# Kernel optimization log

Hardware: AMD Instinct MI355X
Metric: run time of the kernel (lower is better)

The kernel has to match this reference:

```python
"""Hybrid decoder block with parallel head groups (Hymba-style integration).

One layer, with every token mixer applied causally:
  adaLN(c) -> RMSNorm + shift/scale -> ONE combined input projection whose columns are
  partitioned between two head groups:
    group A (512 wide): HGRN2 gated linear recurrence with state expansion (4 heads,
             key/state dim 128, value dim 128), computed chunkwise, then per-head
             RMSNorm with a swish output gate
    group B (512 wide): Conformer convolution module (GLU -> causal depthwise conv
             of width 31 -> per-position group LayerNorm over 8 channel groups -> swish)
  -> concatenation over head groups -> ONE output projection -> adaLN gate -> residual add
  -> RMSNorm + shift/scale -> ConvGLU FFN (up-projection -> causal depthwise conv of
     width 3 on the gate branch -> GELU -> product with value branch -> down-projection)
  -> adaLN gate -> residual add
  -> final RMSNorm.
Inputs: x (BATCH, SEQ, D_MODEL), c (BATCH, D_MODEL), and the parameters below.
Output: (BATCH, SEQ, D_MODEL).
"""
import jax, jax.numpy as jnp
from jax import lax

D_MODEL = 1024
BATCH = 16
SEQ = 2048
DEPTH = 1

D_MIX = D_MODEL
HG_WIDTH = D_MIX // 2
CV_WIDTH = D_MIX - HG_WIDTH
HG_HEAD_K = 128
HG_HEADS = HG_WIDTH // HG_HEAD_K
HG_HEAD_V = HG_WIDTH // HG_HEADS
CHUNK = 64
CV_KERNEL = 31
CV_GROUPS = 8
FFN_KERNEL = 3
D_FF = 2752
N_MOD = 6
EPS = 1e-6
IN_COLS = 4 * HG_WIDTH + 2 * CV_WIDTH


def rms_norm(x, g):
    x32 = x.astype(jnp.float32)
    y = x32 * lax.rsqrt(jnp.mean(x32 * x32, axis=-1, keepdims=True) + EPS)
    return (y * g.astype(jnp.float32)).astype(x.dtype)


def causal_dwconv(u, w, b):
    kw = w.shape[0]
    y = lax.conv_general_dilated(
        u, w[:, None, :].astype(u.dtype), window_strides=(1,),
        padding=[(kw - 1, 0)], dimension_numbers=("NWC", "WIO", "NWC"),
        feature_group_count=u.shape[-1])
    return y + b.astype(u.dtype)


def hgrn2_recurrence(q, f_logit, i, lb):
    """q, f_logit: (B,T,H,K); i: (B,T,H,V); lb: (H,K) lower bound in (0,1).
    f_t = lb + (1-lb) sigmoid(f_logit_t); S_t = diag(f_t) S_{t-1} + (1-f_t) outer i_t;
    o_t = S_t^T q_t. Chunkwise: exact intra-chunk part plus carried inter-chunk state."""
    B, T, H, K = q.shape
    V = i.shape[-1]
    n = T // CHUNK
    q32 = q.astype(jnp.float32)
    lb32 = lb.astype(jnp.float32)
    f = lb32 + (1.0 - lb32) * jax.nn.sigmoid(f_logit.astype(jnp.float32))
    logf = jnp.log(f)
    k32 = 1.0 - f
    v32 = i.astype(jnp.float32)

    def to_chunks(a):
        return a.reshape(B, n, CHUNK, H, a.shape[-1]).transpose(1, 0, 3, 2, 4)

    mask = jnp.tril(jnp.ones((CHUNK, CHUNK), dtype=bool))[:, :, None]

    def step(S, inp):
        qc, kc, vc, gc = inp
        b = jnp.cumsum(gc, axis=2)
        o_inter = jnp.einsum('bhtk,bhkv->bhtv', qc * jnp.exp(b), S)
        diff = b[:, :, :, None, :] - b[:, :, None, :, :]
        decay = jnp.exp(jnp.where(mask, diff, -jnp.inf))
        A = jnp.einsum('bhtk,bhsk,bhtsk->bhts', qc, kc, decay)
        o = o_inter + jnp.einsum('bhts,bhsv->bhtv', A, vc)
        b_last = b[:, :, -1:, :]
        S_new = (jnp.exp(b_last[:, :, 0, :])[..., None] * S
                 + jnp.einsum('bhsk,bhsv->bhkv', kc * jnp.exp(b_last - b), vc))
        return S_new, o

    S0 = jnp.zeros((B, H, K, V), jnp.float32)
    _, o = lax.scan(step, S0, (to_chunks(q32), to_chunks(k32), to_chunks(v32), to_chunks(logf)))
    return o.transpose(1, 0, 3, 2, 4).reshape(B, T, H, V)


def setup_inputs(seed: int = 0) -> dict:
    key = jax.random.key(seed)
    ks = jax.random.split(key, 20)
    f32 = jnp.float32
    nrm = lambda k, s, sc: jax.random.normal(k, s, f32) * sc
    return {
        "x": nrm(ks[0], (BATCH, SEQ, D_MODEL), 1.0),
        "c": nrm(ks[1], (BATCH, D_MODEL), 1.0),
        "lb_table": 1.0 + nrm(ks[2], (DEPTH + 1, HG_WIDTH), 0.1),
        "w_ada": nrm(ks[3], (DEPTH, D_MODEL, N_MOD * D_MODEL), D_MODEL ** -0.5),
        "b_ada": nrm(ks[4], (DEPTH, N_MOD * D_MODEL), 0.01),
        "norm1_g": 1.0 + nrm(ks[5], (DEPTH, D_MODEL), 0.02),
        "w_in": nrm(ks[6], (DEPTH, D_MODEL, IN_COLS), D_MODEL ** -0.5),
        "hgrn_norm_g": 1.0 + nrm(ks[7], (DEPTH, HG_HEAD_V), 0.02),
        "conv_w": nrm(ks[8], (DEPTH, CV_KERNEL, CV_WIDTH), CV_KERNEL ** -0.5),
        "conv_b": nrm(ks[9], (DEPTH, CV_WIDTH), 0.01),
        "conv_norm_g": 1.0 + nrm(ks[10], (DEPTH, CV_WIDTH), 0.02),
        "conv_norm_b": nrm(ks[11], (DEPTH, CV_WIDTH), 0.01),
        "w_out": nrm(ks[12], (DEPTH, D_MIX, D_MODEL), D_MIX ** -0.5),
        "norm2_g": 1.0 + nrm(ks[13], (DEPTH, D_MODEL), 0.02),
        "w_gu": nrm(ks[14], (DEPTH, D_MODEL, 2 * D_FF), D_MODEL ** -0.5),
        "ffn_conv_w": nrm(ks[15], (DEPTH, FFN_KERNEL, D_FF), FFN_KERNEL ** -0.5),
        "ffn_conv_b": nrm(ks[16], (DEPTH, D_FF), 0.01),
        "w_down": nrm(ks[17], (DEPTH, D_FF, D_MODEL), D_FF ** -0.5),
        "final_norm_g": 1.0 + nrm(ks[18], (D_MODEL,), 0.02),
    }


def reference(x, c, lb_table, w_ada, b_ada, norm1_g, w_in, hgrn_norm_g, conv_w, conv_b,
              conv_norm_g, conv_norm_b, w_out, norm2_g, w_gu, ffn_conv_w, ffn_conv_b,
              w_down, final_norm_g):
    B, T, _ = x.shape
    dt = x.dtype
    lb_all = jnp.cumsum(jax.nn.softmax(lb_table.astype(jnp.float32), axis=0), axis=0)
    c_act = jax.nn.silu(c)
    h = x
    for l in range(DEPTH):
        mod = (c_act @ w_ada[l] + b_ada[l]).astype(dt)
        sh1, sc1, g1, sh2, sc2, g2 = [m[:, None, :] for m in jnp.split(mod, N_MOD, axis=-1)]

        u = rms_norm(h, norm1_g[l]) * (1 + sc1) + sh1
        z = u @ w_in[l]
        zq, zf, zi, zg, za, zb = jnp.split(z, 6, axis=-1)
        hs = lambda a: a.reshape(B, T, HG_HEADS, HG_HEAD_K)
        lb = lb_all[l].reshape(HG_HEADS, HG_HEAD_K)
        o = hgrn2_recurrence(hs(zq), hs(zf), zi.reshape(B, T, HG_HEADS, HG_HEAD_V), lb)
        o = o * lax.rsqrt(jnp.mean(o * o, axis=-1, keepdims=True) + EPS)
        o = o * hgrn_norm_g[l].astype(jnp.float32)
        o = o.reshape(B, T, HG_WIDTH).astype(dt) * jax.nn.silu(zg)
        v = za * jax.nn.sigmoid(zb)
        v = causal_dwconv(v, conv_w[l], conv_b[l])
        v32 = v.astype(jnp.float32).reshape(B, T, CV_GROUPS, CV_WIDTH // CV_GROUPS)
        mu = jnp.mean(v32, axis=-1, keepdims=True)
        var = jnp.mean(jnp.square(v32 - mu), axis=-1, keepdims=True)
        v32 = ((v32 - mu) * lax.rsqrt(var + EPS)).reshape(B, T, CV_WIDTH)
        v = (v32 * conv_norm_g[l] + conv_norm_b[l]).astype(dt)
        v = jax.nn.silu(v)
        mix = jnp.concatenate([o, v], axis=-1) @ w_out[l]
        h = h + g1 * mix

        u = rms_norm(h, norm2_g[l]) * (1 + sc2) + sh2
        gate, val = jnp.split(u @ w_gu[l], 2, axis=-1)
        gate = causal_dwconv(gate, ffn_conv_w[l], ffn_conv_b[l])
        y = (jax.nn.gelu(gate, approximate=False) * val) @ w_down[l]
        h = h + g2 * y
    return rms_norm(h, final_norm_g)
```

## Files before the change

kernel.hip:

```cpp
#include <hip/hip_runtime.h>
#include <hip/hip_cooperative_groups.h>
#include <cstdio>
#include <cstdint>
namespace cg = cooperative_groups;
namespace pg8 {
#define PG8_LAS __attribute__((address_space(3)))
typedef unsigned short bf16_t;
typedef short bf16x8 __attribute__((ext_vector_type(8)));
typedef float f32x4 __attribute__((ext_vector_type(4)));
typedef unsigned u32x4 __attribute__((ext_vector_type(4)));
constexpr int BM = 256, BK = 64, HALF = 128, HTB = HALF * BK * 2  , STAGE_BYTES = 8 * HTB, NXCD = 8, WGM = 8;

__host__ __device__ __forceinline__ int lds_byte(int r, int c) { const int st = (r >> 4) * 2 + (c >> 5), rr = r & 15, cc = c & 31, ob = rr * 64 + cc * 2; return st * 1024 + (ob ^ (((ob >> 9) & 1) << 5)); }
__host__ __device__ __forceinline__ void stage_rc(int b, int& R, int& C) { const int st = b / 1024, sb = b % 1024, swz = sb ^ (((sb >> 9) & 1) << 5); R = (st >> 1) * 16 + swz / 64; C = (st & 1) * 32 + (swz % 64) / 2; }
__host__ __device__ __forceinline__ int perm32(int rho) { const int n = rho >> 4, i = rho & 15; return 8 * (i >> 2) + 4 * n + (i & 3); }

struct Unit { int pm, pn; };
struct Gemm { const bf16_t* A; const bf16_t* Bt; int M, N, K; };

struct StaticOrder {
    int nM, nN, nwg, G, c;
    __host__ __device__ void init(int M, int N, int G_, int c_) { nM = M / BM; nN = N / BM; nwg = nM * nN; G = G_; c = c_; }
    __host__ __device__ bool next(int i, Unit& u) const {
        const long L = (long)i * G + c; if (L >= nwg) return false;
        int wgid = (int)L; { const int q = nwg / NXCD, r = nwg % NXCD, xcd = wgid % NXCD, off = wgid / NXCD; wgid = (xcd < r ? xcd * (q + 1) : r * (q + 1) + (xcd - r) * q) + off; }
        const int nig = WGM * nN, gid = wgid / nig, fm = gid * WGM, gsz = (nM - fm) < WGM ? (nM - fm) : WGM;
        u.pm = fm + ((wgid % nig) % gsz); u.pn = (wgid % nig) / gsz; return true;
    }
    __device__ __forceinline__ void a_ready(const Unit&) const {}
    __device__ __forceinline__ void done(const Unit&) const {}
};

__device__ __forceinline__ unsigned cvt_pk_bf16(float lo, float hi) { unsigned r; asm volatile("v_cvt_pk_bf16_f32 %0, %1, %2" : "=v"(r) : "v"(lo), "v"(hi)); return r; }
typedef float f32x2 __attribute__((ext_vector_type(2)));
__device__ __forceinline__ f32x2 gelu_pk(f32x2 v) {
    const f32x2 av = __builtin_elementwise_abs(v), d = av * 0.2316418882f + 1.0f;
    f32x2 t; t.x = __builtin_amdgcn_rcpf(d.x); t.y = __builtin_amdgcn_rcpf(d.y);
    f32x2 q = t * 0.5307027145f + (-0.7265760135f); q = q * t + 0.7107068705f; q = q * t + (-0.142248368f); q = q * t + 0.127414796f; q = q * t;
    const f32x2 s = (v * v) * (-0.72134752044f);
    f32x2 e; e.x = __builtin_amdgcn_exp2f(s.x); e.y = __builtin_amdgcn_exp2f(s.y);
    const f32x2 m = v * (q * e), r = v - m;
    f32x2 o; o.x = v.x < 0.f ? m.x : r.x; o.y = v.y < 0.f ? m.y : r.y; return o;
}
__device__ __forceinline__ float sigm(float x) { return 1.0f / (1.0f + __expf(-x)); }
__device__ __forceinline__ u32x4 pack8(const f32x4 v0, const f32x4 v1) { u32x4 w; w.x = cvt_pk_bf16(v0[0], v0[1]); w.y = cvt_pk_bf16(v0[2], v0[3]); w.z = cvt_pk_bf16(v1[0], v1[1]); w.w = cvt_pk_bf16(v1[2], v1[3]); return w; }

struct EpiPlain {
    static constexpr bool PERM = true, AFTER_DRAIN = false;
    bf16_t* O; int ldc;
    __device__ __forceinline__ void operator()(const f32x4 (&acc)[2][2][4][2], const Unit& u, int wr, int wc, int fr, int fq) const {
        const int row0 = u.pm * BM + wr * 64 + fr, col0 = u.pn * BM + wc * 32 + 8 * fq;
#pragma unroll
        for (int ai = 0; ai < 2; ++ai)
#pragma unroll
            for (int m = 0; m < 4; ++m) { bf16_t* rowp = O + (size_t)(row0 + ai * HALF + m * 16) * ldc + col0;
#pragma unroll
                for (int bj = 0; bj < 2; ++bj) *(u32x4*)(rowp + bj * HALF) = pack8(acc[ai][bj][m][0], acc[ai][bj][m][1]); }
    }
};

struct EpiIn {
    static constexpr bool PERM = true, AFTER_DRAIN = false;
    unsigned char* base0; const float* lbt; const float* hng;
    __device__ __forceinline__ void operator()(const f32x4 (&acc)[2][2][4][2], const Unit& u, int wr, int wc, int fr, int fq) const {
        const int row0 = u.pm * BM + wr * 64 + fr; const int sec = u.pn >> 1;
        if (sec == 0 || sec == 2 || sec == 3) {
            bf16_t* base = (bf16_t*)(base0 + (size_t)(sec == 0 ? 0 : sec - 1) * (32u << 20));
            const int col0 = (u.pn & 1) * BM + wc * 32 + 8 * fq;
            f32x4 n0 = {1.f, 1.f, 1.f, 1.f}, n1 = n0;
            if (sec == 3) { n0 = *(const f32x4*)(hng + wc * 32 + 8 * fq); n1 = *(const f32x4*)(hng + wc * 32 + 8 * fq + 4); }
#pragma unroll
            for (int ai = 0; ai < 2; ++ai)
#pragma unroll
                for (int m = 0; m < 4; ++m) { bf16_t* rowp = base + (size_t)(row0 + ai * HALF + m * 16) * 512 + col0;
#pragma unroll
                    for (int bj = 0; bj < 2; ++bj) { f32x4 v0 = acc[ai][bj][m][0], v1 = acc[ai][bj][m][1];
                        if (sec == 3) {
#pragma unroll
                            for (int e = 0; e < 4; ++e) { v0[e] = v0[e] * sigm(v0[e]) * n0[e]; v1[e] = v1[e] * sigm(v1[e]) * n1[e]; } }
                        *(u32x4*)(rowp + bj * HALF) = pack8(v0, v1); } }
        } else if (sec == 1) {
            const int col0 = (u.pn & 1) * BM + wc * 32 + 8 * fq;
            f32x4 lb[2][2];
#pragma unroll
            for (int bj = 0; bj < 2; ++bj)
#pragma unroll
                for (int n = 0; n < 2; ++n) { const f32x4 t0 = *(const f32x4*)(lbt + col0 + bj * HALF + 4 * n), t1 = *(const f32x4*)(lbt + 512 + col0 + bj * HALF + 4 * n);
#pragma unroll
                    for (int e = 0; e < 4; ++e) lb[bj][n][e] = 1.0f / (1.0f + __expf(t1[e] - t0[e])); }
#pragma unroll
            for (int ai = 0; ai < 2; ++ai)
#pragma unroll
                for (int m = 0; m < 4; ++m) { float* rowp = (float*)(base0 + (size_t)(128u << 20)) + (size_t)(row0 + ai * HALF + m * 16) * 512 + col0;
#pragma unroll
                    for (int bj = 0; bj < 2; ++bj)
#pragma unroll
                        for (int n = 0; n < 2; ++n) { f32x4 v = acc[ai][bj][m][n], o;
#pragma unroll
                            for (int e = 0; e < 4; ++e) o[e] = __logf(lb[bj][n][e] + (1.0f - lb[bj][n][e]) * sigm(v[e]));
                            *(f32x4*)(rowp + bj * HALF + 4 * n) = o; } }
        } else {
            const int col0 = (u.pn - 8) * HALF + wc * 32 + 8 * fq;
#pragma unroll
            for (int ai = 0; ai < 2; ++ai)
#pragma unroll
                for (int m = 0; m < 4; ++m) { f32x4 o[2];
#pragma unroll
                    for (int n = 0; n < 2; ++n)
#pragma unroll
                        for (int e = 0; e < 4; ++e) o[n][e] = acc[ai][0][m][n][e] * sigm(acc[ai][1][m][n][e]);
                    *(u32x4*)((bf16_t*)(base0 + (size_t)(96u << 20)) + (size_t)(row0 + ai * HALF + m * 16) * 512 + col0) = pack8(o[0], o[1]); }
        }
    }
};

struct EpiRes {
    static constexpr bool PERM = true, AFTER_DRAIN = false;
    const float* base; float* out; const float* gate;
    __device__ __forceinline__ void operator()(const f32x4 (&acc)[2][2][4][2], const Unit& u, int wr, int wc, int fr, int fq) const {
        const int row0 = u.pm * BM + wr * 64 + fr, col0 = u.pn * BM + wc * 32 + 8 * fq;
        const float* gp = gate + (size_t)((u.pm * BM) >> 11) * 6144 + col0;
        f32x4 gv[2][2];
#pragma unroll
        for (int bj = 0; bj < 2; ++bj)
#pragma unroll
            for (int n = 0; n < 2; ++n) gv[bj][n] = *(const f32x4*)(gp + bj * HALF + 4 * n);
#pragma unroll
        for (int ai = 0; ai < 2; ++ai)
#pragma unroll
            for (int m = 0; m < 4; ++m) { const size_t off = (size_t)(row0 + ai * HALF + m * 16) * 1024 + col0;
#pragma unroll
                for (int bj = 0; bj < 2; ++bj)
#pragma unroll
                    for (int n = 0; n < 2; ++n) { const f32x4 b = *(const f32x4*)(base + off + bj * HALF + 4 * n);
                        *(f32x4*)(out + off + bj * HALF + 4 * n) = b + gv[bj][n] * acc[ai][bj][m][n]; } }
    }
};
__device__ __forceinline__ float dpp_ror1(float v) { return __int_as_float(__builtin_amdgcn_update_dpp(0, __float_as_int(v), 0x121, 0xF, 0xF, false)); }
__device__ __forceinline__ float dpp_ror2(float v) { return __int_as_float(__builtin_amdgcn_update_dpp(0, __float_as_int(v), 0x122, 0xF, 0xF, false)); }
struct EpiGU {
    static constexpr bool PERM = true, AFTER_DRAIN = false;
    bf16_t* ACT; float* SIDE; const float* fcw; const float* fcb;
    __device__ __forceinline__ void operator()(const f32x4 (&acc)[2][2][4][2], const Unit& u, int wr, int wc, int fr, int fq) const {
        const int jb = u.pn * HALF + wc * 32 + 8 * fq;
        f32x4 w0[2], w1[2], w2[2], bb[2];
#pragma unroll
        for (int n = 0; n < 2; ++n) {
            if (jb < 2752) { w0[n] = *(const f32x4*)(fcw + jb + 4 * n); w1[n] = *(const f32x4*)(fcw + 2752 + jb + 4 * n); w2[n] = *(const f32x4*)(fcw + 2 * 2752 + jb + 4 * n); bb[n] = *(const f32x4*)(fcb + jb + 4 * n); }
            else { w0[n] = (f32x4){0.f, 0.f, 0.f, 0.f}; w1[n] = w0[n]; w2[n] = w0[n]; bb[n] = w0[n]; } }
#pragma unroll
        for (int ai = 0; ai < 2; ++ai) {
            const int strip = 4 * u.pm + 2 * ai + wr;
#pragma unroll
            for (int m = 0; m < 4; ++m) {
                const size_t row = (size_t)(u.pm * BM + ai * HALF + wr * 64 + m * 16 + fr);
// ... 155 lines not shown
#endif

#define LAS __attribute__((address_space(3)))
typedef unsigned short bf16;
typedef unsigned v4u __attribute__((ext_vector_type(4)));
typedef unsigned v2u __attribute__((ext_vector_type(2)));
typedef float f32x4 __attribute__((ext_vector_type(4)));
typedef float f32x2 __attribute__((ext_vector_type(2)));
typedef float f32x16 __attribute__((ext_vector_type(16)));
typedef short bf16x8 __attribute__((ext_vector_type(8)));
#define LDS_WAIT() asm volatile("s_waitcnt lgkmcnt(0)" ::: "memory")
using pg8::cvt_pk_bf16;
using pg8::sigm;
__device__ __forceinline__ float bflo(unsigned u) { return __uint_as_float(u << 16); }
__device__ __forceinline__ float bfhi(unsigned u) { return __uint_as_float(u & 0xffff0000u); }
__device__ __forceinline__ float wave_sum(float v) {
#pragma unroll
    for (int o = 1; o < 64; o <<= 1) v += __shfl_xor(v, o);
    return v;
}

__device__ __forceinline__ void tr_item(const float* W, int ldw, int srcK, int sn0, bf16* WT, int Kd, int dn0, int k0, LAS float* scr, int lane) {
    const bool zero = (sn0 < 0) || (k0 >= srcK);
    if (!zero) {
#pragma unroll 8
        for (int i = 0; i < 32; ++i) { const int kk = 2 * i + (lane >> 5); scr[kk * 33 + (lane & 31)] = W[(size_t)(k0 + kk) * ldw + sn0 + (lane & 31)]; }
    }
    LDS_WAIT(); asm volatile("" ::: "memory");
    const int c = lane & 7;
#pragma unroll
    for (int j = 0; j < 4; ++j) { const int n = (lane >> 3) + 8 * j; const LAS float* s = scr + (8 * c) * 33 + n;
        v4u o = (v4u){0u, 0u, 0u, 0u};
        if (!zero) { o.x = cvt_pk_bf16(s[0 * 33], s[1 * 33]); o.y = cvt_pk_bf16(s[2 * 33], s[3 * 33]); o.z = cvt_pk_bf16(s[4 * 33], s[5 * 33]); o.w = cvt_pk_bf16(s[6 * 33], s[7 * 33]); }
        *(v4u*)(WT + (size_t)(dn0 + n) * Kd + k0 + 8 * c) = o; }
    LDS_WAIT(); asm volatile("" ::: "memory");
}

#define XB_TMO      128
#define XB_XCNT(j)  (256  + 64 * (j))
#define XB_XSUB(j)  (1280 + 64 * (j))
#define XB_XGEN(j)  (2304 + 64 * (j))
#define XB_TOP      3328
#define XB_TOPGEN   3392
#define XCD_BAR_WORDS 3456
#define XB_SPIN_CAP (1u << 18)

__device__ __forceinline__ unsigned xb_ld(unsigned* p)              { return __hip_atomic_load(p, __ATOMIC_RELAXED, __HIP_MEMORY_SCOPE_AGENT); }
__device__ __forceinline__ unsigned xb_add(unsigned* p, unsigned v) { return __hip_atomic_fetch_add(p, v, __ATOMIC_RELAXED, __HIP_MEMORY_SCOPE_AGENT); }
__device__ __forceinline__ unsigned xb_xcc_id() { return (unsigned)__builtin_amdgcn_s_getreg((3 << 11) | 20) & 0xFu; }
#define XB_SPIN(cond, bar) do { unsigned _sp = 0; while (cond) { __builtin_amdgcn_s_sleep(1); \
    if ((++_sp & 255u) == 0u) { if (xb_ld(&(bar)[XB_TMO])) break; if (_sp > XB_SPIN_CAP) { atomicAdd(&(bar)[XB_TMO], 1u); break; } } } } while (0)

struct XcdBarrier {
    unsigned* bar; unsigned x;
    volatile LAS unsigned* st;
};

__device__ __forceinline__ XcdBarrier xcd_barrier_post(unsigned* bar, volatile LAS unsigned* st) {
    XcdBarrier b; b.bar = bar; b.x = xb_xcc_id(); b.st = st;
    if (threadIdx.x == 0) (void)xb_add(&bar[XB_XCNT(b.x)], 1u);
    return b;
}
__device__ __forceinline__ void xcd_barrier_complete(unsigned* bar, unsigned x, unsigned& nloc, unsigned& nx) {
    const unsigned G = gridDim.x * gridDim.y * gridDim.z;
    unsigned sum, cnt, mine, sp = 0u;
    for (;;) {
        sum = 0u; cnt = 0u; mine = 0u;
#pragma unroll
        for (unsigned j = 0; j < 16; ++j) { const unsigned c = xb_ld(&bar[XB_XCNT(j)]); sum += c; cnt += (c > 0u) ? 1u : 0u; mine = (j == x) ? c : mine; }
        if (sum == G) break;
        __builtin_amdgcn_s_sleep(1);
        if ((++sp & 255u) == 0u) { if (xb_ld(&bar[XB_TMO])) break; if (sp > XB_SPIN_CAP) { atomicAdd(&bar[XB_TMO], 1u); break; } }
    }
    nloc = mine > 0u ? mine : 1u; nx = cnt > 0u ? cnt : 1u;
}

__device__ __forceinline__ void xcd_barrier(const XcdBarrier& b) {
    asm volatile("s_waitcnt vmcnt(0)" ::: "memory");
    __syncthreads();
    if (threadIdx.x == 0) {
        unsigned* bar = b.bar;
        __builtin_amdgcn_s_waitcnt(0);
        unsigned nloc = b.st[0], nx = b.st[1];
        if (nloc == 0u) { xcd_barrier_complete(bar, b.x, nloc, nx); b.st[0] = nloc; b.st[1] = nx; }
        const unsigned old = xb_add(&bar[XB_XSUB(b.x)], 1u);
        const unsigned gen = old / nloc;
        if (old + 1u == (gen + 1u) * nloc) {
            __builtin_amdgcn_fence(__ATOMIC_RELEASE, "agent");
            asm volatile("s_waitcnt vmcnt(0)" ::: "memory");
            const unsigned og = xb_add(&bar[XB_TOP], 1u);
            const unsigned tg = og / nx;
            if (og + 1u == (tg + 1u) * nx) xb_add(&bar[XB_TOPGEN], 1u);
            else XB_SPIN(xb_ld(&bar[XB_TOPGEN]) == tg, bar);
            __builtin_amdgcn_fence(__ATOMIC_ACQUIRE, "agent");
            xb_add(&bar[XB_XGEN(b.x)], 1u);
            asm volatile("s_waitcnt vmcnt(0)" ::: "memory");
        } else {
            XB_SPIN(xb_ld(&bar[XB_XGEN(b.x)]) == gen, bar);
            __builtin_amdgcn_fence(__ATOMIC_ACQUIRE, "agent");
            asm volatile("s_waitcnt vmcnt(0)" ::: "memory");
        }
    }
    __syncthreads();
}

struct Ptrs {
    const float *x, *c, *lbt, *w_ada, *b_ada, *n1g, *w_in, *hng, *cw, *cb, *cng, *cnb, *w_out, *n2g, *w_gu, *fcw, *fcb, *w_dn, *fng;
    float* out; unsigned char* ws;
};

__device__ __forceinline__ void p0_prologue(const Ptrs& P, LAS unsigned char* lds, int tid, int G) {
    const int wave = __builtin_amdgcn_readfirstlane(tid >> 6), lane = tid & 63;
    LAS float* cs = (LAS float*)(lds + 131072);
    float* modp = (float*)(P.ws + WS_MODP);
    for (int bi = blockIdx.x; bi < 192; bi += G) {
        const int kc = bi / 12, j = (bi % 12) * 512 + tid;
        __syncthreads();
        for (int e = tid; e < 1024; e += NT) { const int kk = e >> 4, b = e & 15; const float cv = P.c[b * D + kc * 64 + kk]; cs[kk * 16 + b] = cv * sigm(cv); }
        __syncthreads();
        f32x4 a0 = {0.f, 0.f, 0.f, 0.f}, a1 = a0, a2 = a0, a3 = a0;
        const float* wp = P.w_ada + (size_t)(kc * 64) * NMOD + j;
#pragma unroll 8
        for (int kk = 0; kk < 64; ++kk) { const float w = wp[(size_t)kk * NMOD]; const LAS f32x4* c4 = (const LAS f32x4*)(cs + kk * 16);
            a0 += c4[0] * w; a1 += c4[1] * w; a2 += c4[2] * w; a3 += c4[3] * w; }
        float* o = modp + (size_t)(kc * 16) * NMOD + j;
#pragma unroll
        for (int e = 0; e < 4; ++e) { o[(size_t)(e) * NMOD] = a0[e]; o[(size_t)(4 + e) * NMOD] = a1[e]; o[(size_t)(8 + e) * NMOD] = a2[e]; o[(size_t)(12 + e) * NMOD] = a3[e]; }
    }
    __syncthreads();
    LAS float* scr = (LAS float*)(lds + wave * 16384);
    const int gw = blockIdx.x * NWAVES + wave, NGW = G * NWAVES;
    constexpr int I_IN = 16 * (NIN / 32), I_OUT = 16 * (D / 32), I_GU = 16 * (NGU / 32), I_DN = (DFFP / 64) * (D / 32);
    bf16* WIN = (bf16*)(P.ws + WS_WIN); bf16* WOUT = (bf16*)(P.ws + WS_WOUT); bf16* WGU = (bf16*)(P.ws + WS_WGU); bf16* WDN = (bf16*)(P.ws + WS_WDN);
    for (int it = gw; it < I_IN + I_OUT + I_GU + I_DN; it += NGW) {
        int r = it;
        if (r < I_IN) { const int nb = r % (NIN / 32), kb = r / (NIN / 32), dn0 = nb * 32; int sn0 = dn0;
            if (dn0 >= 2048) { const int q = dn0 - 2048, j = q >> 8, rr = q & 255; sn0 = rr < 128 ? 2048 + 128 * j + rr : 2560 + 128 * j + (rr - 128); }
// ... 145 lines not shown
    using namespace hg;
    const int w = __builtin_amdgcn_readfirstlane(tid >> 6), lane = tid & 63, l31 = lane & 31, hi = lane >> 5;
    const int bt = w & 1, bv = w >> 1, k0 = 2 * lane;
    HgCtx X;
    X.w = w; X.l31 = l31; X.hi = hi;
    X.qe_w = QE_OFF + ((8 * w) * RS + k0) * 2; X.ket_w = KET_OFF + (k0 * RT + 8 * w) * 2; X.v_w = V_OFF + ((tid >> 4) * RS + (tid & 15) * 8) * 2;
    X.laneA = (l31 * RS + 8 * hi) * 2; X.laneB = (l31 * RT + 8 * hi) * 2;
    X.a_rd_ke_u = KE_OFF + (32 * (w & 1)) * RS * 2; X.a_rd_qe_u = QE_OFF + (32 * (w >> 1)) * RS * 2; X.o_rd_qe_u = QE_OFF + (32 * bt) * RS * 2; X.o_rd_sb_u = SB_OFF + (32 * bv) * RS * 2;
    X.a_rd_u = A_OFF + (32 * bt) * RT * 2; X.ket_rd_u = KET_OFF + (64 * (w & 1)) * RT * 2;
    X.v_rd = V_OFF + ((8 * hi) * RS + 32 * bv + l31) * 2;
    X.a_wr = A_OFF + ((32 * (w >> 1) + l31) * RT + 32 * (w & 1) + 4 * hi) * 2; X.sb_wr = SB_OFF + ((32 * bv + l31) * RS + 64 * (w & 1) + 4 * hi) * 2;
    X.ebl_rd = EBL_OFF + (64 * (w & 1) + 4 * hi) * 4; X.ss_wr = SS_OFF + (bv * 64 + 32 * bt + l31) * 4; X.ss_rd = SS_OFF + (32 * bt + l31) * 4; X.tot_rd = TOT_OFF + k0 * 4;
    OPQ(X.qe_w); OPQ(X.ket_w); OPQ(X.v_w); OPQ(X.laneA); OPQ(X.laneB); OPQ(X.v_rd); OPQ(X.a_wr); OPQ(X.sb_wr); OPQ(X.ebl_rd); OPQ(X.ss_wr); OPQ(X.ss_rd); OPQ(X.tot_rd);
    __syncthreads();
    for (int e = tid; e < 128 * RS * 2 / 16; e += NT) LDSW(v4u, SB_OFF + e * 16) = (v4u){0u, 0u, 0u, 0u};
    f32x16 S0, S1;
#pragma unroll
    for (int r = 0; r < 16; ++r) { S0[r] = 0.f; S1[r] = 0.f; }
    const size_t rowb = (size_t)b * SEQ;
    X.lfp = LOGF + (rowb + 8 * w) * 512 + 128 * h; X.lf_o = k0 * 4;
    X.qp = Q + (rowb + 8 * w) * 512 + 128 * h; X.q_o = k0 * 2;
    X.vp = I + rowb * 512 + 128 * h; X.v_o = ((tid >> 4) * 512 + (tid & 15) * 8) * 2;
    X.gp = G + (rowb + 32 * bt) * 512 + 128 * h + 32 * bv; X.g_o = (l31 * 512 + 4 * hi) * 2;
    X.op = MIX + (rowb + 32 * bt) * 1024 + 128 * h + 32 * bv; X.o_o = (l31 * 1024 + 4 * hi) * 2;
    OPQ(X.lf_o); OPQ(X.q_o); OPQ(X.v_o); OPQ(X.g_o); OPQ(X.o_o);

    f32x2 lfA[8], lfB[8]; unsigned qqA[8], qqB[8]; v4u vvA[2], vvB[2];
#pragma unroll
    for (int i = 0; i < 8; ++i) { lfA[i] = *(const f32x2*)((const char*)(X.lfp + (size_t)i * 512) + X.lf_o); qqA[i] = *(const unsigned*)((const char*)(X.qp + (size_t)i * 512) + X.q_o);
                                  lfB[i] = *(const f32x2*)((const char*)(X.lfp + (size_t)(64 + i) * 512) + X.lf_o); qqB[i] = *(const unsigned*)((const char*)(X.qp + (size_t)(64 + i) * 512) + X.q_o); }
#pragma unroll
    for (int j = 0; j < 2; ++j) { vvA[j] = *(const v4u*)((const char*)(X.vp + (size_t)(32 * j) * 512) + X.v_o); vvB[j] = *(const v4u*)((const char*)(X.vp + (size_t)(64 + 32 * j) * 512) + X.v_o); }
    v2u ggA[4], ggB[4];
#pragma unroll
    for (int j = 0; j < 4; ++j) { ggA[j] = *(const v2u*)((const char*)(X.gp + 8 * j) + X.g_o); ggB[j] = ggA[j]; }
    { float t0 = 0.f, t1 = 0.f;
#pragma unroll
      for (int i = 0; i < 8; ++i) { t0 += lfA[i].x; t1 += lfA[i].y; }
      LDSW(f32x2, X.tot_rd + w * 512) = (f32x2){t0, t1}; }
    __syncthreads();
#pragma unroll 1
    for (int c = 0; c < SEQ / 64; c += 2) {
        hg_chunk(lds, X, c, lfA, qqA, vvA, lfB, ggA, ggB, S0, S1);
        hg_chunk(lds, X, c + 1, lfB, qqB, vvB, lfA, ggB, ggA, S0, S1);
    }
}

#define DPP_ADD(v, ctrl) v += __int_as_float(__builtin_amdgcn_update_dpp(0, __float_as_int(v), ctrl, 0xF, 0xF, false))
__device__ __forceinline__ float wave_sum_dpp(float v) {
    DPP_ADD(v, 0xB1); DPP_ADD(v, 0x4E); DPP_ADD(v, 0x141); DPP_ADD(v, 0x140);
    const int iv = __float_as_int(v);
    return (__int_as_float(__builtin_amdgcn_readlane(iv, 0)) + __int_as_float(__builtin_amdgcn_readlane(iv, 16))) + (__int_as_float(__builtin_amdgcn_readlane(iv, 32)) + __int_as_float(__builtin_amdgcn_readlane(iv, 48)));
}
__device__ __forceinline__ void conv_unit(int unit, const bf16* VG, const float* cw, const float* cb, const float* cng, const float* cnb, bf16* MIX, int lane) {
    const int tr = unit & 15, g = (unit >> 4) & 7, b = unit >> 7;
    const int c = 64 * g + lane, t0 = 128 * tr;
    float wt[31];
#pragma unroll
    for (int j = 0; j < 31; ++j) wt[j] = cw[j * 512 + c];
    const float bias = cb[c], gam = cng[c], bet = cnb[c];
    const bf16* vp = VG + (size_t)b * SEQ * 512 + c;
    bf16* op = MIX + (size_t)b * SEQ * 1024 + 512 + c;
    float win[38]; bf16 nxt[8];
#pragma unroll
    for (int i = 0; i < 30; ++i) { const int t = t0 - 30 + i; win[i] = t >= 0 ? bflo((unsigned)vp[(size_t)t * 512]) : 0.f; }
#pragma unroll
    for (int i = 0; i < 8; ++i) nxt[i] = vp[(size_t)(t0 + i) * 512];
#pragma unroll 1
    for (int blk = 0; blk < 16; ++blk) {
        const int tb = t0 + 8 * blk;
#pragma unroll
        for (int i = 0; i < 8; ++i) win[30 + i] = bflo((unsigned)nxt[i]);
        if (blk + 1 < 16) {
#pragma unroll
            for (int i = 0; i < 8; ++i) nxt[i] = vp[(size_t)(tb + 8 + i) * 512];
        }
        float y[8], s1[8], s2[8];
#pragma unroll
        for (int o = 0; o < 8; ++o) { float a = bias;
#pragma unroll
            for (int j = 0; j < 31; ++j) a += wt[j] * win[o + j];
            y[o] = a; }
#pragma unroll
        for (int o = 0; o < 8; ++o) { s1[o] = wave_sum_dpp(y[o]); s2[o] = wave_sum_dpp(y[o] * y[o]); }
#pragma unroll
        for (int o = 0; o < 8; ++o) {
            const float mean = s1[o] * (1.f / 64.f), var = fmaxf(s2[o] * (1.f / 64.f) - mean * mean, 0.f);
            const float yn = (y[o] - mean) * rsqrtf(var + EPS) * gam + bet, r = yn * sigm(yn);
            op[(size_t)(tb + o) * 1024] = (bf16)(cvt_pk_bf16(r, 0.f) & 0xffffu);
        }
#pragma unroll
        for (int i = 0; i < 30; ++i) win[i] = win[i + 8];
    }
}

__device__ __forceinline__ void ffn_fixup(const float* SIDE, bf16* ACT, const float* fcw, const float* fcb, int tid, int G) {
    constexpr int NCO = DFFP / 8, NITEMS = (M / 64) * 2 * NCO;
    for (int it = blockIdx.x * NT + tid; it < NITEMS; it += G * NT) {
        const int co = it % NCO, sr = it / NCO, r = sr & 1, st = sr >> 1, j0 = 8 * co;
        bf16* ap = ACT + (size_t)(64 * st + r) * DFFP + j0;
        if (j0 >= DFF) { *(v4u*)ap = (v4u){0u, 0u, 0u, 0u}; continue; }
        const bool first = (st & 31) == 0;
        const float* s0 = SIDE + (size_t)(st * 6) * DFFP + j0; const float* sp = SIDE + (size_t)((first ? st : st - 1) * 6) * DFFP + j0;
        float o[8];
#pragma unroll
        for (int h4 = 0; h4 < 2; ++h4) {
            const f32x4 g0 = *(const f32x4*)(s0 + (size_t)r * DFFP + 4 * h4), vl = *(const f32x4*)(s0 + (size_t)(4 + r) * DFFP + 4 * h4);
            f32x4 g1, g2; const f32x4 z = {0.f, 0.f, 0.f, 0.f};
            const f32x4 t62 = first ? z : *(const f32x4*)(sp + (size_t)2 * DFFP + 4 * h4), t63 = first ? z : *(const f32x4*)(sp + (size_t)3 * DFFP + 4 * h4);
            if (r == 0) { g1 = t63; g2 = t62; } else { g1 = *(const f32x4*)(s0 + 4 * h4); g2 = t63; }
            const f32x4 w0 = *(const f32x4*)(fcw + j0 + 4 * h4), w1 = *(const f32x4*)(fcw + DFF + j0 + 4 * h4), w2 = *(const f32x4*)(fcw + 2 * DFF + j0 + 4 * h4), bb = *(const f32x4*)(fcb + j0 + 4 * h4);
#pragma unroll
            for (int e = 0; e < 4; ++e) { const float y = w0[e] * g2[e] + w1[e] * g1[e] + w2[e] * g0[e] + bb[e]; o[4 * h4 + e] = 0.5f * y * (1.f + erff(y * 0.70710678118f)) * vl[e]; }
        }
        v4u pk; pk.x = cvt_pk_bf16(o[0], o[1]); pk.y = cvt_pk_bf16(o[2], o[3]); pk.z = cvt_pk_bf16(o[4], o[5]); pk.w = cvt_pk_bf16(o[6], o[7]);
        *(v4u*)ap = pk;
    }
}

struct Args { const float* in[19]; float* out; unsigned char* ws; int ph_lo, ph_hi; };
#define PHASE_IDS() int tid = threadIdx.x; asm volatile("" : "+v"(tid)); const int lane = tid & 63, wave = __builtin_amdgcn_readfirstlane(tid >> 6); (void)lane; (void)wave; \
    unsigned char* ws = args.ws; asm volatile("" : "+s"(ws))
__global__ void __launch_bounds__(NT, 2) fwd_mega(Args args) {
    extern __shared__ __attribute__((aligned(16))) unsigned char lds_raw[];
    LAS unsigned char* lds = (LAS unsigned char*)lds_raw;
    cg::grid_group grid = cg::this_grid();
    const int G = gridDim.x;
    const int lo = args.ph_lo, hi = args.ph_hi;
    if (threadIdx.x < 2) ((volatile LAS unsigned*)(lds + XB_LDS_OFF))[threadIdx.x] = 0u;
    __syncthreads();
    const XcdBarrier bar = xcd_barrier_post((unsigned*)args.ws, (volatile LAS unsigned*)(lds + XB_LDS_OFF));
#ifndef PROBE_PHASE
#define PROBE_PHASE -1
#endif
#define IN(k) (lo <= (k) && (k) < hi)
#define REP(k) _Pragma("unroll 1") for (int rep_ = 0; rep_ < ((k) == PROBE_PHASE ? 2 : 1); ++rep_, ((k) == PROBE_PHASE && rep_ == 1) ? grid.sync() : (void)0)
#define SEAM(k) do { if (IN(k) && IN((k) + 1)) { if (args.ph_hi > N_PHASES) grid.sync(); else xcd_barrier(bar); } } while (0)
    const int RPB = M / G, row_lo = blockIdx.x * RPB, row_hi = row_lo + RPB, bat = row_lo / SEQ;
    LAS float* scl = (LAS float*)(lds); LAS float* sft = (LAS float*)(lds + 4096);

    REP(0) if (IN(0)) { PHASE_IDS();
        Ptrs P;
        P.x = args.in[0]; P.c = args.in[1]; P.lbt = args.in[2]; P.w_ada = args.in[3]; P.b_ada = args.in[4]; P.n1g = args.in[5]; P.w_in = args.in[6]; P.hng = args.in[7]; P.cw = args.in[8]; P.cb = args.in[9];
        P.cng = args.in[10]; P.cnb = args.in[11]; P.w_out = args.in[12]; P.n2g = args.in[13]; P.w_gu = args.in[14]; P.fcw = args.in[15]; P.fcb = args.in[16]; P.w_dn = args.in[17]; P.fng = args.in[18];
        P.out = args.out; P.ws = ws;
        p0_prologue(P, lds, tid, G); } SEAM(0);

    REP(1) if (IN(1)) { PHASE_IDS();
        float* MOD = (float*)(ws + WS_MOD); const float* MODP = (const float*)(ws + WS_MODP); const float* b_ada = args.in[4]; const float* n1g = args.in[5];
        for (int it = blockIdx.x * NT + tid; it < BATCH * NMOD; it += G * NT) { const int b = it / NMOD, j = it % NMOD; float s = b_ada[j];
            for (int kc = 0; kc < 16; ++kc) s += MODP[(size_t)(kc * 16 + b) * NMOD + j];
            MOD[it] = s; }
        for (int e = tid; e < 2048; e += NT) { const int j = e;
            float s = b_ada[j];
            for (int kc = 0; kc < 16; ++kc) s += MODP[(size_t)(kc * 16 + bat) * NMOD + j];
            if (j < 1024) sft[j] = s; else scl[j - 1024] = n1g[j - 1024] * (1.f + s); }
        __syncthreads();
        modnorm_rows(args.in[0], (bf16*)(ws + WS_U), row_lo, row_hi, scl, sft, wave, lane);
        __syncthreads();
    } SEAM(1);

    REP(2) if (IN(2)) { PHASE_IDS();
        pg8::Gemm g{(const bf16*)(ws + WS_U), (const bf16*)(ws + WS_WIN), M, NIN, D}; pg8::StaticOrder S; S.init(M, NIN, G, (int)blockIdx.x);
        pg8::EpiIn E{ws + WS_Q, args.in[2], args.in[7]};
        pg8::gemm_phase<pg8::EpiIn, pg8::StaticOrder, true, true>(lds, g, S, E);
    } SEAM(2);

    REP(3) if (IN(3)) { PHASE_IDS();
        bf16 *Qb = (bf16*)(ws + WS_Q), *Ib = (bf16*)(ws + WS_I), *Gb = (bf16*)(ws + WS_G), *VG = (bf16*)(ws + WS_VG), *MIX = (bf16*)(ws + WS_MIX); const float* LOGF = (const float*)(ws + WS_LOGF);
        const int NH = G >= 128 ? 64 : (G > 1 ? G / 2 : 1);
        if ((int)blockIdx.x < NH) { for (int u = blockIdx.x; u < BATCH * 4; u += NH) hgrn_unit(lds, u >> 2, u & 3, Qb, LOGF, Ib, Gb, args.in[7], MIX, tid); }
        if ((int)blockIdx.x >= NH || G == 1) { const int nb = G == 1 ? 1 : G - NH, bi = G == 1 ? 0 : blockIdx.x - NH;
            for (int u = bi * NWAVES + wave; u < BATCH * 8 * 16; u += nb * NWAVES) conv_unit(u, VG, args.in[8], args.in[9], args.in[10], args.in[11], MIX, lane); }
        __syncthreads();
    } SEAM(3);

    REP(4) if (IN(4)) { PHASE_IDS();
        pg8::Gemm g{(const bf16*)(ws + WS_MIX), (const bf16*)(ws + WS_WOUT), M, D, D}; pg8::StaticOrder S; S.init(M, D, G, (int)blockIdx.x);
        pg8::EpiRes E{args.in[0], args.out, (const float*)(ws + WS_MOD) + 2 * D};
        pg8::gemm_phase<pg8::EpiRes, pg8::StaticOrder, true, true>(lds, g, S, E);
    } SEAM(4);

    REP(5) if (IN(5)) { PHASE_IDS();
        const float* MOD = (const float*)(ws + WS_MOD); const float* n2g = args.in[13];
        for (int e = tid; e < 1024; e += NT) { sft[e] = MOD[(size_t)bat * NMOD + 3 * D + e]; scl[e] = n2g[e] * (1.f + MOD[(size_t)bat * NMOD + 4 * D + e]); }
        __syncthreads();
        modnorm_rows(args.out, (bf16*)(ws + WS_U), row_lo, row_hi, scl, sft, wave, lane);
        __syncthreads();
    } SEAM(5);

    REP(6) if (IN(6)) { PHASE_IDS();
        pg8::Gemm g{(const bf16*)(ws + WS_U), (const bf16*)(ws + WS_WGU), M, NGU, D}; pg8::StaticOrder S; S.init(M, NGU, G, (int)blockIdx.x);
        pg8::EpiGU E{(bf16*)(ws + WS_ACT), (float*)(ws + WS_SIDE), args.in[15], args.in[16]};
        pg8::gemm_phase<pg8::EpiGU, pg8::StaticOrder, true, true>(lds, g, S, E);
    } SEAM(6);

    REP(7) if (IN(7)) { PHASE_IDS(); ffn_fixup((const float*)(ws + WS_SIDE), (bf16*)(ws + WS_ACT), args.in[15], args.in[16], tid, G); } SEAM(7);

    REP(8) if (IN(8)) { PHASE_IDS();
        pg8::Gemm g{(const bf16*)(ws + WS_ACT), (const bf16*)(ws + WS_WDN), M, D, DFFP}; pg8::StaticOrder S; S.init(M, D, G, (int)blockIdx.x);
        pg8::EpiRes E{args.out, args.out, (const float*)(ws + WS_MOD) + 5 * D};
        pg8::gemm_phase<pg8::EpiRes, pg8::StaticOrder, true, true>(lds, g, S, E);
    } SEAM(8);

    if (IN(9)) { PHASE_IDS();
        f32x4 gn[4];
#pragma unroll
        for (int j = 0; j < 4; ++j) gn[j] = *(const f32x4*)(args.in[18] + 4 * lane + 256 * j);
        for (int m = blockIdx.x * NWAVES + wave; m < M; m += G * NWAVES) {
            f32x4* xr = (f32x4*)(args.out + (size_t)m * D) + lane;
            f32x4 v[4]; float s = 0.f;
#pragma unroll
            for (int j = 0; j < 4; ++j) { v[j] = xr[64 * j]; s += (v[j].x * v[j].x + v[j].y * v[j].y) + (v[j].z * v[j].z + v[j].w * v[j].w); }
            const float rstd = rsqrtf(wave_sum(s) * (1.f / D) + EPS);
#pragma unroll
            for (int j = 0; j < 4; ++j) xr[64 * j] = v[j] * rstd * gn[j];
        }
    }
#undef IN
#undef SEAM
}

extern "C" void kernel_launch(void* const* d_in, const int* in_sizes, int n_in, void* d_out, int out_size, void* d_ws, size_t ws_size, hipStream_t stream) {
    static int grid = 0;
    if (grid == 0) {
        if (n_in != 19 || in_sizes[0] != M * D || out_size != M * D || ws_size < WS_END) { fprintf(stderr, "kernel_launch: unexpected shapes (n_in %d, in0 %d, out %d, ws %zu)\n", n_in, n_in > 0 ? in_sizes[0] : -1, out_size, ws_size); grid = -1; return; }
        int dev = 0, cus = 0, per_cu = 0;
        if (hipGetDevice(&dev) != hipSuccess || hipDeviceGetAttribute(&cus, hipDeviceAttributeMultiprocessorCount, dev) != hipSuccess) { grid = -1; return; }
        if (hipFuncSetAttribute((const void*)fwd_mega, hipFuncAttributeMaxDynamicSharedMemorySize, LDS_BYTES) != hipSuccess) { fprintf(stderr, "kernel_launch: hipFuncSetAttribute failed\n"); grid = -1; return; }
        if (hipOccupancyMaxActiveBlocksPerMultiprocessor(&per_cu, (const void*)fwd_mega, NT, LDS_BYTES) != hipSuccess || per_cu < 1) { fprintf(stderr, "kernel_launch: occupancy query says %d\n", per_cu); per_cu = 1; }
        (void)hipGetLastError();
        grid = cus;
        while (grid > 1 && ((M % grid) != 0 || (SEQ % (M / grid)) != 0)) --grid;
        if (grid != 256) fprintf(stderr, "kernel_launch: note: grid %d (built for 256 CUs)\n", grid);
    }
    if (grid < 0) return;
    Args a{};
    for (int i = 0; i < 19; ++i) a.in[i] = (const float*)d_in[i];
    a.out = (float*)d_out; a.ws = (unsigned char*)d_ws;
#if MK_N_LAUNCHES == 1
    if (hipMemsetAsync(d_ws, 0, 16384, stream) != hipSuccess) { fprintf(stderr, "kernel_launch: memset failed\n"); return; }
    a.ph_lo = 0; a.ph_hi = N_PHASES;
    void* kargs[] = {&a};
    hipError_t e = hipLaunchCooperativeKernel((const void*)fwd_mega, dim3(grid), dim3(NT), kargs, LDS_BYTES, stream);
    if (e != hipSuccess) fprintf(stderr, "kernel_launch: cooperative launch failed: %s (grid %d)\n", hipGetErrorString(e), grid);
#else
    for (int p = 0; p < N_PHASES; ++p) { a.ph_lo = p; a.ph_hi = p + 1; hipLaunchKernelGGL(fwd_mega, dim3(grid), dim3(NT), LDS_BYTES, stream, a); }
#endif
}
```

Measured before the change: 1.200 ms.

## Overlap conv-branch input GEMM with HGRN recurrence and vectorize conv unit

The input-projection GEMM is split. Phase 2 now computes only the first 2048 columns (the HGRN sections). The remaining 1024 columns (the GLU conv-branch input) are computed in phase 3 by the non-HGRN blocks while 64 blocks run the HGRN recurrence, and a sub-barrier over those blocks precedes the depthwise conv. The conv unit is also reworked: each lane handles two channels with packed f32x2 FMAs, time tiles shrink to 32, and half-wave DPP reductions serve the group norm. The aim is to hide the serial HGRN phase behind GEMM work and to raise conv parallelism, at the cost of a smaller GEMM grid and an extra barrier.

```diff
diff --git a/kernel.hip b/kernel.hip
--- a/kernel.hip
+++ b/kernel.hip
@@ -61,12 +61,12 @@
 
 struct EpiIn {
     static constexpr bool PERM = true, AFTER_DRAIN = false;
-    unsigned char* base0; const float* lbt; const float* hng;
+    unsigned char* base0; const float* lbt; const float* hng; int pn_off;
     __device__ __forceinline__ void operator()(const f32x4 (&acc)[2][2][4][2], const Unit& u, int wr, int wc, int fr, int fq) const {
-        const int row0 = u.pm * BM + wr * 64 + fr; const int sec = u.pn >> 1;
+        const int row0 = u.pm * BM + wr * 64 + fr; const int pnf = u.pn + pn_off, sec = pnf >> 1;
         if (sec == 0 || sec == 2 || sec == 3) {
             bf16_t* base = (bf16_t*)(base0 + (size_t)(sec == 0 ? 0 : sec - 1) * (32u << 20));
-            const int col0 = (u.pn & 1) * BM + wc * 32 + 8 * fq;
+            const int col0 = (pnf & 1) * BM + wc * 32 + 8 * fq;
             f32x4 n0 = {1.f, 1.f, 1.f, 1.f}, n1 = n0;
             if (sec == 3) { n0 = *(const f32x4*)(hng + wc * 32 + 8 * fq); n1 = *(const f32x4*)(hng + wc * 32 + 8 * fq + 4); }
 #pragma unroll
@@ -80,7 +80,7 @@
                             for (int e = 0; e < 4; ++e) { v0[e] = v0[e] * sigm(v0[e]) * n0[e]; v1[e] = v1[e] * sigm(v1[e]) * n1[e]; } }
                         *(u32x4*)(rowp + bj * HALF) = pack8(v0, v1); } }
         } else if (sec == 1) {
-            const int col0 = (u.pn & 1) * BM + wc * 32 + 8 * fq;
+            const int col0 = (pnf & 1) * BM + wc * 32 + 8 * fq;
             f32x4 lb[2][2];
 #pragma unroll
             for (int bj = 0; bj < 2; ++bj)
@@ -100,7 +100,7 @@
                             for (int e = 0; e < 4; ++e) o[e] = __logf(lb[bj][n][e] + (1.0f - lb[bj][n][e]) * sigm(v[e]));
                             *(f32x4*)(rowp + bj * HALF + 4 * n) = o; } }
         } else {
-            const int col0 = (u.pn - 8) * HALF + wc * 32 + 8 * fq;
+            const int col0 = (pnf - 8) * HALF + wc * 32 + 8 * fq;
 #pragma unroll
             for (int ai = 0; ai < 2; ++ai)
 #pragma unroll
@@ -362,17 +362,17 @@
     if ((++_sp & 255u) == 0u) { if (xb_ld(&(bar)[XB_TMO])) break; if (_sp > XB_SPIN_CAP) { atomicAdd(&(bar)[XB_TMO], 1u); break; } } } } while (0)
 
 struct XcdBarrier {
-    unsigned* bar; unsigned x;
+    unsigned* bar; unsigned x; unsigned expect;
     volatile LAS unsigned* st;
 };
 
-__device__ __forceinline__ XcdBarrier xcd_barrier_post(unsigned* bar, volatile LAS unsigned* st) {
-    XcdBarrier b; b.bar = bar; b.x = xb_xcc_id(); b.st = st;
+__device__ __forceinline__ XcdBarrier xcd_barrier_post(unsigned* bar, volatile LAS unsigned* st, unsigned expect, bool member) {
+    XcdBarrier b; b.bar = bar; b.x = xb_xcc_id(); b.st = st; b.expect = expect;
+    if (!member) return b;
     if (threadIdx.x == 0) (void)xb_add(&bar[XB_XCNT(b.x)], 1u);
     return b;
 }
-__device__ __forceinline__ void xcd_barrier_complete(unsigned* bar, unsigned x, unsigned& nloc, unsigned& nx) {
-    const unsigned G = gridDim.x * gridDim.y * gridDim.z;
+__device__ __forceinline__ void xcd_barrier_complete(unsigned* bar, unsigned x, unsigned G, unsigned& nloc, unsigned& nx) {
     unsigned sum, cnt, mine, sp = 0u;
     for (;;) {
         sum = 0u; cnt = 0u; mine = 0u;
@@ -392,7 +392,7 @@
         unsigned* bar = b.bar;
         __builtin_amdgcn_s_waitcnt(0);
         unsigned nloc = b.st[0], nx = b.st[1];
-        if (nloc == 0u) { xcd_barrier_complete(bar, b.x, nloc, nx); b.st[0] = nloc; b.st[1] = nx; }
+        if (nloc == 0u) { xcd_barrier_complete(bar, b.x, b.expect, nloc, nx); b.st[0] = nloc; b.st[1] = nx; }
         const unsigned old = xb_add(&bar[XB_XSUB(b.x)], 1u);
         const unsigned gen = old / nloc;
         if (old + 1u == (gen + 1u) * nloc) {
@@ -644,42 +644,51 @@
     const int iv = __float_as_int(v);
     return (__int_as_float(__builtin_amdgcn_readlane(iv, 0)) + __int_as_float(__builtin_amdgcn_readlane(iv, 16))) + (__int_as_float(__builtin_amdgcn_readlane(iv, 32)) + __int_as_float(__builtin_amdgcn_readlane(iv, 48)));
 }
+constexpr int CT = 32, CONV_UNITS = BATCH * 4 * (SEQ / CT);
+__device__ __forceinline__ float half_sum_dpp(float v, bool upper) {
+    DPP_ADD(v, 0xB1); DPP_ADD(v, 0x4E); DPP_ADD(v, 0x141); DPP_ADD(v, 0x140);
+    const int iv = __float_as_int(v);
+    const float a = __int_as_float(__builtin_amdgcn_readlane(iv, 0)) + __int_as_float(__builtin_amdgcn_readlane(iv, 16));
+    const float b = __int_as_float(__builtin_amdgcn_readlane(iv, 32)) + __int_as_float(__builtin_amdgcn_readlane(iv, 48));
+    return upper ? b : a;
+}
 __device__ __forceinline__ void conv_unit(int unit, const bf16* VG, const float* cw, const float* cb, const float* cng, const float* cnb, bf16* MIX, int lane) {
-    const int tr = unit & 15, g = (unit >> 4) & 7, b = unit >> 7;
-    const int c = 64 * g + lane, t0 = 128 * tr;
-    float wt[31];
-#pragma unroll
-    for (int j = 0; j < 31; ++j) wt[j] = cw[j * 512 + c];
-    const float bias = cb[c], gam = cng[c], bet = cnb[c];
+    constexpr int NTR = SEQ / CT;
+    const int tr = unit % NTR, gp = (unit / NTR) & 3, b = unit / (NTR * 4);
+    const int c = 128 * gp + 2 * lane, t0 = CT * tr; const bool upper = lane >= 32;
+    f32x2 wt[31];
+#pragma unroll
+    for (int j = 0; j < 31; ++j) wt[j] = *(const f32x2*)(cw + j * 512 + c);
+    const f32x2 bias = *(const f32x2*)(cb + c), gam = *(const f32x2*)(cng + c), bet = *(const f32x2*)(cnb + c);
     const bf16* vp = VG + (size_t)b * SEQ * 512 + c;
     bf16* op = MIX + (size_t)b * SEQ * 1024 + 512 + c;
-    float win[38]; bf16 nxt[8];
-#pragma unroll
-    for (int i = 0; i < 30; ++i) { const int t = t0 - 30 + i; win[i] = t >= 0 ? bflo((unsigned)vp[(size_t)t * 512]) : 0.f; }
-#pragma unroll
-    for (int i = 0; i < 8; ++i) nxt[i] = vp[(size_t)(t0 + i) * 512];
+    f32x2 win[38]; unsigned nxt[8];
+#pragma unroll
+    for (int i = 0; i < 30; ++i) { const int t = t0 - 30 + i; const unsigned u = t >= 0 ? *(const unsigned*)(vp + (size_t)t * 512) : 0u; win[i] = (f32x2){bflo(u), bfhi(u)}; }
+#pragma unroll
+    for (int i = 0; i < 8; ++i) nxt[i] = *(const unsigned*)(vp + (size_t)(t0 + i) * 512);
 #pragma unroll 1
-    for (int blk = 0; blk < 16; ++blk) {
+    for (int blk = 0; blk < CT / 8; ++blk) {
         const int tb = t0 + 8 * blk;
 #pragma unroll
-        for (int i = 0; i < 8; ++i) win[30 + i] = bflo((unsigned)nxt[i]);
-        if (blk + 1 < 16) {
-#pragma unroll
-            for (int i = 0; i < 8; ++i) nxt[i] = vp[(size_t)(tb + 8 + i) * 512];
+        for (int i = 0; i < 8; ++i) win[30 + i] = (f32x2){bflo(nxt[i]), bfhi(nxt[i])};
+        if (blk + 1 < CT / 8) {
+#pragma unroll
+            for (int i = 0; i < 8; ++i) nxt[i] = *(const unsigned*)(vp + (size_t)(tb + 8 + i) * 512);
         }
-        float y[8], s1[8], s2[8];
-#pragma unroll
-        for (int o = 0; o < 8; ++o) { float a = bias;
-#pragma unroll
-            for (int j = 0; j < 31; ++j) a += wt[j] * win[o + j];
+        f32x2 y[8]; float s1[8], s2[8];
+#pragma unroll
+        for (int o = 0; o < 8; ++o) { f32x2 a = bias;
+#pragma unroll
+            for (int j = 0; j < 31; ++j) a = __builtin_elementwise_fma(wt[j], win[o + j], a);
             y[o] = a; }
 #pragma unroll
-        for (int o = 0; o < 8; ++o) { s1[o] = wave_sum_dpp(y[o]); s2[o] = wave_sum_dpp(y[o] * y[o]); }
+        for (int o = 0; o < 8; ++o) { const f32x2 q = y[o] * y[o]; s1[o] = half_sum_dpp(y[o].x + y[o].y, upper); s2[o] = half_sum_dpp(q.x + q.y, upper); }
 #pragma unroll
         for (int o = 0; o < 8; ++o) {
-            const float mean = s1[o] * (1.f / 64.f), var = fmaxf(s2[o] * (1.f / 64.f) - mean * mean, 0.f);
-            const float yn = (y[o] - mean) * rsqrtf(var + EPS) * gam + bet, r = yn * sigm(yn);
-            op[(size_t)(tb + o) * 1024] = (bf16)(cvt_pk_bf16(r, 0.f) & 0xffffu);
+            const float mean = s1[o] * (1.f / 64.f), var = fmaxf(s2[o] * (1.f / 64.f) - mean * mean, 0.f), rs = rsqrtf(var + EPS);
+            const f32x2 yn = (y[o] - mean) * (gam * rs) + bet;
+            *(unsigned*)(op + (size_t)(tb + o) * 1024) = cvt_pk_bf16(yn.x * sigm(yn.x), yn.y * sigm(yn.y));
         }
 #pragma unroll
         for (int i = 0; i < 30; ++i) win[i] = win[i + 8];
@@ -719,9 +728,11 @@
     cg::grid_group grid = cg::this_grid();
     const int G = gridDim.x;
     const int lo = args.ph_lo, hi = args.ph_hi;
-    if (threadIdx.x < 2) ((volatile LAS unsigned*)(lds + XB_LDS_OFF))[threadIdx.x] = 0u;
+    if (threadIdx.x < 8) ((volatile LAS unsigned*)(lds + XB_LDS_OFF))[threadIdx.x] = 0u;
     __syncthreads();
-    const XcdBarrier bar = xcd_barrier_post((unsigned*)args.ws, (volatile LAS unsigned*)(lds + XB_LDS_OFF));
+    const XcdBarrier bar = xcd_barrier_post((unsigned*)args.ws, (volatile LAS unsigned*)(lds + XB_LDS_OFF), (unsigned)G, true);
+    const int NH = G >= 128 ? 64 : 0;
+    const XcdBarrier subbar = xcd_barrier_post((unsigned*)args.ws + 4096, (volatile LAS unsigned*)(lds + XB_LDS_OFF + 16), (unsigned)(G - NH), (int)blockIdx.x >= NH);
 #ifndef PROBE_PHASE
 #define PROBE_PHASE -1
 #endif
@@ -753,17 +764,25 @@
     } SEAM(1);
 
     REP(2) if (IN(2)) { PHASE_IDS();
-        pg8::Gemm g{(const bf16*)(ws + WS_U), (const bf16*)(ws + WS_WIN), M, NIN, D}; pg8::StaticOrder S; S.init(M, NIN, G, (int)blockIdx.x);
-        pg8::EpiIn E{ws + WS_Q, args.in[2], args.in[7]};
+        const int NA = NH > 0 ? 2048 : NIN;
+        pg8::Gemm g{(const bf16*)(ws + WS_U), (const bf16*)(ws + WS_WIN), M, NA, D}; pg8::StaticOrder S; S.init(M, NA, G, (int)blockIdx.x);
+        pg8::EpiIn E{ws + WS_Q, args.in[2], args.in[7], 0};
         pg8::gemm_phase<pg8::EpiIn, pg8::StaticOrder, true, true>(lds, g, S, E);
     } SEAM(2);
 
     REP(3) if (IN(3)) { PHASE_IDS();
         bf16 *Qb = (bf16*)(ws + WS_Q), *Ib = (bf16*)(ws + WS_I), *Gb = (bf16*)(ws + WS_G), *VG = (bf16*)(ws + WS_VG), *MIX = (bf16*)(ws + WS_MIX); const float* LOGF = (const float*)(ws + WS_LOGF);
-        const int NH = G >= 128 ? 64 : (G > 1 ? G / 2 : 1);
         if ((int)blockIdx.x < NH) { for (int u = blockIdx.x; u < BATCH * 4; u += NH) hgrn_unit(lds, u >> 2, u & 3, Qb, LOGF, Ib, Gb, args.in[7], MIX, tid); }
-        if ((int)blockIdx.x >= NH || G == 1) { const int nb = G == 1 ? 1 : G - NH, bi = G == 1 ? 0 : blockIdx.x - NH;
-            for (int u = bi * NWAVES + wave; u < BATCH * 8 * 16; u += nb * NWAVES) conv_unit(u, VG, args.in[8], args.in[9], args.in[10], args.in[11], MIX, lane); }
+        else {
+            if (NH > 0) {
+                pg8::Gemm g{(const bf16*)(ws + WS_U), (const bf16*)(ws + WS_WIN) + (size_t)2048 * D, M, 1024, D}; pg8::StaticOrder S; S.init(M, 1024, G - NH, (int)blockIdx.x - NH);
+                pg8::EpiIn E{ws + WS_Q, args.in[2], args.in[7], 8};
+                pg8::gemm_phase<pg8::EpiIn, pg8::StaticOrder, true, true>(lds, g, S, E);
+                xcd_barrier(subbar);
+            }
+            if (NH == 0) { for (int u = blockIdx.x; u < BATCH * 4; u += G) hgrn_unit(lds, u >> 2, u & 3, Qb, LOGF, Ib, Gb, args.in[7], MIX, tid); }
+            const int nb = G - NH, bi = blockIdx.x - NH;
+            for (int u = bi * NWAVES + wave; u < CONV_UNITS; u += nb * NWAVES) conv_unit(u, VG, args.in[8], args.in[9], args.in[10], args.in[11], MIX, lane); }
         __syncthreads();
     } SEAM(3);
 
@@ -831,7 +850,7 @@
     for (int i = 0; i < 19; ++i) a.in[i] = (const float*)d_in[i];
     a.out = (float*)d_out; a.ws = (unsigned char*)d_ws;
 #if MK_N_LAUNCHES == 1
-    if (hipMemsetAsync(d_ws, 0, 16384, stream) != hipSuccess) { fprintf(stderr, "kernel_launch: memset failed\n"); return; }
+    if (hipMemsetAsync(d_ws, 0, 32768, stream) != hipSuccess) { fprintf(stderr, "kernel_launch: memset failed\n"); return; }
     a.ph_lo = 0; a.ph_hi = N_PHASES;
     void* kargs[] = {&a};
     hipError_t e = hipLaunchCooperativeKernel((const void*)fwd_mega, dim3(grid), dim3(NT), kargs, LDS_BYTES, stream);
```

New measurement: 1.153 ms. -4.0%, faster.
